# Kernel optimization log

Hardware: AMD Instinct MI355X
Metric: run time of the kernel (lower is better)

## Reference

```python
"""Interleaved hybrid decoder trunk: four pre-norm residual layers; layer i uses token mixer (i mod 4) and every layer ends with a gated ConvFFN.
Mixers: 0 multi-scale causal pooling (PoolFormer), 1 diagonal complex SSM (S5), 2 RG-LRU recurrent block (Hawk/Griffin), 3 stick-breaking attention with QK-norm.
Input x: (BATCH, SEQ, D_MODEL) float32. Output: (BATCH, SEQ, D_MODEL).
"""
import math
import jax, jax.numpy as jnp
from jax import lax

D_MODEL = 1024
BATCH = 16
SEQ = 2048
DEPTH = 4

N_MIXERS = 4
EPS = 1e-6
POOL_WINDOWS = (2, 4, 8, 16)
POOL_GROUP = D_MODEL // len(POOL_WINDOWS)
S5_GROUP = 16
S5_GROUPS = D_MODEL // S5_GROUP
S5_STATE = 64
S5_DT_MIN = 1e-3
S5_DT_MAX = 1e-1
LRU_WIDTH = D_MODEL
LRU_BLOCKS = 4
LRU_BLOCK = LRU_WIDTH // LRU_BLOCKS
LRU_CONV = 4
LRU_C = 8.0
SB_HEADS = 16
SB_HEAD_DIM = D_MODEL // SB_HEADS
SB_Q_BLOCK = 128
FFN_HIDDEN = 2816
FFN_CONV = 3


def n_layers_of(m):
    return len(range(m, DEPTH, N_MIXERS))


def rms_norm(x, g):
    xf = x.astype(jnp.float32)
    y = xf * lax.rsqrt(jnp.mean(xf * xf, axis=-1, keepdims=True) + EPS)
    return (y * g.astype(jnp.float32)).astype(x.dtype)


def causal_depthwise_conv(x, w, b):
    k_width = w.shape[0]
    seq = x.shape[1]
    xp = jnp.pad(x, ((0, 0), (k_width - 1, 0), (0, 0)))
    y = b
    for k in range(k_width):
        y = y + w[k] * xp[:, k:k + seq]
    return y


def linear_scan_combine(left, right):
    a_l, b_l = left
    a_r, b_r = right
    return a_r * a_l, a_r * b_l + b_r


def pool_mixer(x, w, b, scale):
    bsz, seq, _ = x.shape
    xf = x.astype(jnp.float32)
    cs = jnp.pad(jnp.cumsum(xf, axis=1), ((0, 0), (1, 0), (0, 0)))
    pos = jnp.arange(seq)
    groups = []
    for gi, w_len in enumerate(POOL_WINDOWS):
        c = cs[..., gi * POOL_GROUP:(gi + 1) * POOL_GROUP]
        lo = jnp.maximum(pos + 1 - w_len, 0)
        window_sum = c[:, 1:] - jnp.take(c, lo, axis=1)
        count = (pos + 1 - lo).astype(jnp.float32)[:, None]
        groups.append(window_sum / count - xf[..., gi * POOL_GROUP:(gi + 1) * POOL_GROUP])
    d = jnp.stack(groups, axis=2)
    y = jnp.einsum('bsgc,gcd->bsgd', d, w.astype(jnp.float32)).reshape(bsz, seq, D_MODEL) + b
    return (scale * y).astype(x.dtype)


def s5_mixer(x, lam_re, lam_im, log_dt, b_re, b_im, c_re, c_im, d_skip, w_out, b_out):
    f32 = jnp.float32
    bsz, seq, _ = x.shape
    xf = x.astype(f32)
    u = xf.reshape(bsz, seq, S5_GROUPS, S5_GROUP)
    lam = lax.complex(jnp.minimum(lam_re.astype(f32), -1e-4), lam_im.astype(f32))
    dt = jnp.exp(log_dt.astype(f32))[:, None]
    lam_bar = jnp.exp(lam * dt)
    b_bar = ((lam_bar - 1.0) / lam)[..., None] * lax.complex(b_re.astype(f32), b_im.astype(f32))
    bu = lax.complex(jnp.einsum('bsgh,gph->bsgp', u, jnp.real(b_bar)),
                     jnp.einsum('bsgh,gph->bsgp', u, jnp.imag(b_bar)))
    a = jnp.broadcast_to(lam_bar, (seq,) + lam_bar.shape)[None]
    _, states = lax.associative_scan(linear_scan_combine, (a, bu), axis=1)
    y = (jnp.einsum('bsgp,ghp->bsgh', jnp.real(states), c_re.astype(f32))
         - jnp.einsum('bsgp,ghp->bsgh', jnp.imag(states), c_im.astype(f32)))
    y = y.reshape(bsz, seq, D_MODEL) + d_skip.astype(f32) * xf
    y = jax.nn.gelu(y).astype(x.dtype)
    val, gate = jnp.split(y @ w_out + b_out, 2, axis=-1)
    return val * jax.nn.sigmoid(gate)


def rglru_mixer(x, w_in, conv_w, conv_b, w_a, b_a, w_x, b_x, lam, w_out):
    f32 = jnp.float32
    bsz, seq, _ = x.shape
    gate_branch, rec = jnp.split(x @ w_in, 2, axis=-1)
    rec = causal_depthwise_conv(rec, conv_w, conv_b).astype(f32)
    rb = rec.reshape(bsz, seq, LRU_BLOCKS, LRU_BLOCK)
    r = jax.nn.sigmoid(jnp.einsum('bsnc,ncd->bsnd', rb, w_a.astype(f32)).reshape(bsz, seq, LRU_WIDTH) + b_a)
    i = jax.nn.sigmoid(jnp.einsum('bsnc,ncd->bsnd', rb, w_x.astype(f32)).reshape(bsz, seq, LRU_WIDTH) + b_x)
    log_a = -LRU_C * r * jax.nn.softplus(-lam.astype(f32))
    a = jnp.exp(log_a)
    mult = jnp.sqrt(-jnp.expm1(2.0 * log_a))
    _, h = lax.associative_scan(linear_scan_combine, (a, mult * (i * rec)), axis=1)
    y = jax.nn.gelu(gate_branch.astype(f32)) * h
    return y.astype(x.dtype) @ w_out


def stick_breaking_mixer(x, w_qkv, q_g, k_g, w_o):
    bsz, seq, _ = x.shape
    q, k, v = jnp.split(x @ w_qkv, 3, axis=-1)
    to_heads = lambda t: t.reshape(bsz, seq, SB_HEADS, SB_HEAD_DIM).transpose(0, 2, 1, 3)
    q = rms_norm(to_heads(q), q_g)
    k = rms_norm(to_heads(k), k_g)
    v = to_heads(v)
    scale = 1.0 / math.sqrt(SB_HEAD_DIM)
    outs = []
    for start in range(0, seq, SB_Q_BLOCK):
        end = start + SB_Q_BLOCK
        kb, vb = k[:, :, :end], v[:, :, :end]
        z = jnp.einsum('bhtd,bhsd->bhts', q[:, :, start:end], kb).astype(jnp.float32) * scale
        t_pos = start + jnp.arange(SB_Q_BLOCK)[:, None]
        s_pos = jnp.arange(end)[None, :]
        mask = s_pos < t_pos
        log_1m_beta = jnp.where(mask, jax.nn.log_sigmoid(-z), 0.0)
        rest = lax.cumsum(log_1m_beta, axis=3, reverse=True) - log_1m_beta
        att = jnp.where(mask, jnp.exp(jax.nn.log_sigmoid(z) + rest), 0.0)
        outs.append(jnp.einsum('bhts,bhsd->bhtd', att.astype(v.dtype), vb))
    o = jnp.concatenate(outs, axis=2).transpose(0, 2, 1, 3).reshape(bsz, seq, D_MODEL)
    return o @ w_o


def conv_ffn(x, w_in, conv_w, conv_b, w_out):
    h = causal_depthwise_conv(x @ w_in, conv_w, conv_b)
    val, gate = jnp.split(h, 2, axis=-1)
    return (jax.nn.silu(gate) * val) @ w_out


def setup_inputs(seed: int = 0) -> dict:
    key = jax.random.key(seed)
    ks = iter(jax.random.split(key, 40))
    nrm = lambda shape, std: jax.random.normal(next(ks), shape, jnp.float32) * std
    gain = lambda shape: 1.0 + nrm(shape, 0.02)
    nA, nB, nC, nD = (n_layers_of(m) for m in range(N_MIXERS))
    G, P, H = S5_GROUPS, S5_STATE, S5_GROUP
    a0 = jax.random.uniform(next(ks), (nC, LRU_WIDTH), jnp.float32, 0.9, 0.999)
    return {
        "x": nrm((BATCH, SEQ, D_MODEL), 1.0),
        "norm_mix_g": gain((DEPTH, D_MODEL)),
        "norm_ffn_g": gain((DEPTH, D_MODEL)),
        "pool_w": nrm((nA, len(POOL_WINDOWS), POOL_GROUP, POOL_GROUP), POOL_GROUP ** -0.5),
        "pool_b": nrm((nA, D_MODEL), 0.01),
        "pool_scale": 1.0 + nrm((nA, D_MODEL), 0.1),
        "s5_lam_re": -0.5 + nrm((nA * 0 + nB, G, P), 0.01),
        "s5_lam_im": math.pi * jnp.arange(P, dtype=jnp.float32) + nrm((nB, G, P), 0.01),
        "s5_log_dt": jax.random.uniform(next(ks), (nB, G), jnp.float32, math.log(S5_DT_MIN), math.log(S5_DT_MAX)),
        "s5_b_re": nrm((nB, G, P, H), (2 * H) ** -0.5),
        "s5_b_im": nrm((nB, G, P, H), (2 * H) ** -0.5),
        "s5_c_re": nrm((nB, G, H, P), P ** -0.5),
        "s5_c_im": nrm((nB, G, H, P), P ** -0.5),
        "s5_d": nrm((nB, D_MODEL), 1.0),
        "s5_w_out": nrm((nB, D_MODEL, 2 * D_MODEL), D_MODEL ** -0.5),
        "s5_b_out": nrm((nB, 2 * D_MODEL), 0.01),
        "lru_w_in": nrm((nC, D_MODEL, 2 * LRU_WIDTH), D_MODEL ** -0.5),
        "lru_conv_w": nrm((nC, LRU_CONV, LRU_WIDTH), LRU_CONV ** -0.5),
        "lru_conv_b": nrm((nC, LRU_WIDTH), 0.01),
        "lru_w_a": nrm((nC, LRU_BLOCKS, LRU_BLOCK, LRU_BLOCK), LRU_BLOCK ** -0.5),
        "lru_b_a": nrm((nC, LRU_WIDTH), 0.01),
        "lru_w_x": nrm((nC, LRU_BLOCKS, LRU_BLOCK, LRU_BLOCK), LRU_BLOCK ** -0.5),
        "lru_b_x": nrm((nC, LRU_WIDTH), 0.01),
        "lru_lam": jnp.log(a0) - jnp.log1p(-a0),
        "lru_w_out": nrm((nC, LRU_WIDTH, D_MODEL), LRU_WIDTH ** -0.5),
        "sb_w_qkv": nrm((nD, D_MODEL, 3 * D_MODEL), D_MODEL ** -0.5),
        "sb_q_g": gain((nD, SB_HEAD_DIM)),
        "sb_k_g": gain((nD, SB_HEAD_DIM)),
        "sb_w_o": nrm((nD, D_MODEL, D_MODEL), D_MODEL ** -0.5),
        "ffn_w_in": nrm((DEPTH, D_MODEL, 2 * FFN_HIDDEN), D_MODEL ** -0.5),
        "ffn_conv_w": nrm((DEPTH, FFN_CONV, 2 * FFN_HIDDEN), FFN_CONV ** -0.5),
        "ffn_conv_b": nrm((DEPTH, 2 * FFN_HIDDEN), 0.01),
        "ffn_w_out": nrm((DEPTH, FFN_HIDDEN, D_MODEL), FFN_HIDDEN ** -0.5),
    }


def reference(x, norm_mix_g, norm_ffn_g,
              pool_w, pool_b, pool_scale,
              s5_lam_re, s5_lam_im, s5_log_dt, s5_b_re, s5_b_im, s5_c_re, s5_c_im, s5_d, s5_w_out, s5_b_out,
              lru_w_in, lru_conv_w, lru_conv_b, lru_w_a, lru_b_a, lru_w_x, lru_b_x, lru_lam, lru_w_out,
              sb_w_qkv, sb_q_g, sb_k_g, sb_w_o,
              ffn_w_in, ffn_conv_w, ffn_conv_b, ffn_w_out):
    for layer in range(DEPTH):
        m, j = layer % N_MIXERS, layer // N_MIXERS
        h = rms_norm(x, norm_mix_g[layer])
        if m == 0:
            y = pool_mixer(h, pool_w[j], pool_b[j], pool_scale[j])
        elif m == 1:
            y = s5_mixer(h, s5_lam_re[j], s5_lam_im[j], s5_log_dt[j], s5_b_re[j], s5_b_im[j],
                         s5_c_re[j], s5_c_im[j], s5_d[j], s5_w_out[j], s5_b_out[j])
        elif m == 2:
            y = rglru_mixer(h, lru_w_in[j], lru_conv_w[j], lru_conv_b[j], lru_w_a[j], lru_b_a[j],
                            lru_w_x[j], lru_b_x[j], lru_lam[j], lru_w_out[j])
        else:
            y = stick_breaking_mixer(h, sb_w_qkv[j], sb_q_g[j], sb_k_g[j], sb_w_o[j])
        x = x + y.astype(x.dtype)
        f = conv_ffn(rms_norm(x, norm_ffn_g[layer]), ffn_w_in[layer], ffn_conv_w[layer], ffn_conv_b[layer], ffn_w_out[layer])
        x = x + f.astype(x.dtype)
    return x
```

## Files before the change

### kernel.hip

```cpp
#include <hip/hip_runtime.h>
#include <hip/hip_cooperative_groups.h>
#include <cstdio>
#include <cstring>
namespace cg = cooperative_groups;

#define LAS __attribute__((address_space(3)))
typedef unsigned short bf16_t;
typedef short bf16x8 __attribute__((ext_vector_type(8)));
typedef short bf16x4 __attribute__((ext_vector_type(4)));
typedef float f32x4 __attribute__((ext_vector_type(4)));
typedef float f32x16 __attribute__((ext_vector_type(16)));
typedef unsigned u32x4 __attribute__((ext_vector_type(4)));
typedef unsigned u32x2 __attribute__((ext_vector_type(2)));

constexpr int T = 32768, D = 1024, SEQ = 2048, FH = 2816, F2 = 5632;
constexpr int NTHREADS = 512;
constexpr int LDS_BYTES = 147456;
constexpr int XCH_OFF = 131072, MISC_OFF = 131072 + 12288;
constexpr size_t MiB = 1u << 20;
constexpr size_t WS_WPOOL = 1 * MiB, WS_WS5 = 2 * MiB, WS_WLIN = 6 * MiB, WS_WGATE = 10 * MiB, WS_WLOUT = 11 * MiB,
                 WS_WQKV = 13 * MiB, WS_WWO = 19 * MiB, WS_WF1 = 21 * MiB, WS_WF2 = 65 * MiB,
                 WS_HN = 96 * MiB, WS_BIG = 160 * MiB, WS_RAW = 480 * MiB, WS_RAWL = 492 * MiB, WS_END = 496 * MiB;
constexpr size_t ACT = 64 * MiB;

// ... 240 lines not shown
#pragma unroll
                    for (int q = 0; q < 3; ++q) *(f32x4*)(rawu + (3 + q) * 256 + bj * 128 + clb + 4 * n) = acc[1][bj][1 + q][n];
        }
        asm volatile("s_waitcnt lgkmcnt(0)" ::: "memory"); __builtin_amdgcn_s_barrier(); __builtin_amdgcn_s_barrier(); asm volatile("" ::: "memory");
#pragma unroll
        for (int bj = 0; bj < 2; ++bj)
#pragma unroll
            for (int n = 0; n < 2; ++n) {
                const int c0 = col0 + bj * 128 + 4 * n;
                const f32x4 w0 = *(const f32x4*)(cw + c0), w1 = *(const f32x4*)(cw + D + c0), w2 = *(const f32x4*)(cw + 2 * D + c0), w3 = *(const f32x4*)(cw + 3 * D + c0), bb = *(const f32x4*)(cb + c0);
#pragma unroll
                for (int ai = 0; ai < 2; ++ai) {
                    f32x4 h1 = (f32x4){0.f, 0.f, 0.f, 0.f}, h2 = h1, h3 = h1;
                    const int pb = ai * 2 + wr - 1;
                    if (pb >= 0 && fr == 0) { const LAS float* xp = xch + (pb * 3) * 256 + bj * 128 + clb + 4 * n; h1 = *(const LAS f32x4*)(xp); h2 = *(const LAS f32x4*)(xp + 256); h3 = *(const LAS f32x4*)(xp + 512); }
                    float o[4][4];
#pragma unroll
                    for (int j = 0; j < 4; ++j) {
                        const float v0 = acc[ai][bj][0][n][j], v1 = acc[ai][bj][1][n][j], v2 = acc[ai][bj][2][n][j], v3 = acc[ai][bj][3][n][j];
                        const float p3 = dpp_upd<0x111>(h3[j], v3), p2 = dpp_upd<0x111>(h2[j], v2), p1 = dpp_upd<0x111>(h1[j], v1);
                        o[0][j] = bb[j] + w3[j] * v0 + w2[j] * p3 + w1[j] * p2 + w0[j] * p1;
                        o[1][j] = bb[j] + w3[j] * v1 + w2[j] * v0 + w1[j] * p3 + w0[j] * p2;
                        o[2][j] = bb[j] + w3[j] * v2 + w2[j] * v1 + w1[j] * v0 + w0[j] * p3;
                        o[3][j] = bb[j] + w3[j] * v3 + w2[j] * v2 + w1[j] * v1 + w0[j] * v0; }
#pragma unroll
                    for (int m = 0; m < 4; ++m) *(u32x2*)(REC + (size_t)(row0 + ai * 128 + m) * D + c0) = (u32x2){cvt_pk_bf16(o[m][0], o[m][1]), cvt_pk_bf16(o[m][2], o[m][3])};
                }
            }
    }
};
struct EpiGates {
    static constexpr bool PERM = true, ROWPERM = false;
    const bf16_t* REC; bf16_t* LA; bf16_t* BV; const float* b_a; const float* b_x; const float* lam;
    __device__ __forceinline__ void operator()(AccRef acc, const Unit& u, int wr, int wc, int fr, int fq) const {
        const int row0 = u.pm * 256 + wr * 64 + fr, col0 = u.pn * 128 + wc * 32 + 8 * fq;
        u32x4 rws[2][4];
#pragma unroll
        for (int ai = 0; ai < 2; ++ai)
#pragma unroll
            for (int m = 0; m < 4; ++m) rws[ai][m] = *(const u32x4*)(REC + (size_t)(row0 + ai * 128 + m * 16) * D + col0);
#pragma unroll
        for (int n = 0; n < 2; ++n) {
            const f32x4 ba = *(const f32x4*)(b_a + col0 + 4 * n), bx = *(const f32x4*)(b_x + col0 + 4 * n), l = *(const f32x4*)(lam + col0 + 4 * n);
            f32x4 k8;
#pragma unroll
            for (int j = 0; j < 4; ++j) k8[j] = -8.0f * __logf(1.0f + __expf(-l[j]));
#pragma unroll
            for (int ai = 0; ai < 2; ++ai)
#pragma unroll
                for (int m = 0; m < 4; ++m) { const size_t off = (size_t)(row0 + ai * 128 + m * 16) * D + col0 + 4 * n;
                    float lo[4], bo[4];
#pragma unroll
                    for (int j = 0; j < 4; ++j) { const unsigned w = rws[ai][m][2 * n + (j >> 1)]; const float rec = (j & 1) ? bfhi(w) : bflo(w);
                        const float r = sigmoidf_(acc[ai][0][m][n][j] + ba[j]), ig = sigmoidf_(acc[ai][1][m][n][j] + bx[j]);
                        const float la = k8[j] * r; const float mult = __builtin_sqrtf(1.0f - __expf(2.0f * la));
                        lo[j] = la; bo[j] = mult * ig * rec; }
                    *(u32x2*)(LA + off) = (u32x2){cvt_pk_bf16(lo[0], lo[1]), cvt_pk_bf16(lo[2], lo[3])}; *(u32x2*)(BV + off) = (u32x2){cvt_pk_bf16(bo[0], bo[1]), cvt_pk_bf16(bo[2], bo[3])}; }
        }
    }
};
struct EpiQKV {
    static constexpr bool PERM = true, ROWPERM = false;
    bf16_t* QKV; const float* qg; const float* kg;
    __device__ __forceinline__ void operator()(AccRef acc, const Unit& u, int wr, int wc, int fr, int fq) const {
        const int which = u.pn >> 2, row0 = u.pm * 256 + wr * 64 + fr, col0 = (u.pn & 3) * 256 + wc * 64 + 8 * fq;
        bf16_t* dst = QKV + (size_t)which * ((size_t)T * D);
        f32x4 gv[2][2];
#pragma unroll
        for (int bj = 0; bj < 2; ++bj)
#pragma unroll
            for (int n = 0; n < 2; ++n) { const f32x4 a = *(const f32x4*)(qg + 32 * bj + 8 * fq + 4 * n), b = *(const f32x4*)(kg + 32 * bj + 8 * fq + 4 * n);
                gv[bj][n] = which == 0 ? a : (which == 1 ? b : (f32x4){1.f, 1.f, 1.f, 1.f}); }
#pragma unroll
        for (int ai = 0; ai < 2; ++ai)
#pragma unroll
            for (int m = 0; m < 4; ++m) {
                float sc = 1.0f;
                if (which < 2) { float ss = 0.f;
#pragma unroll
                    for (int bj = 0; bj < 2; ++bj)
#pragma unroll
                        for (int n = 0; n < 2; ++n) { const f32x4 v = acc[ai][bj][m][n]; ss += (v[0] * v[0] + v[1] * v[1]) + (v[2] * v[2] + v[3] * v[3]); }
                    ss += __shfl_xor(ss, 16); ss += __shfl_xor(ss, 32);
                    sc = rsqrtf(ss * (1.0f / 64.0f) + 1e-6f) * (which == 0 ? 0.125f : 1.0f); }
                bf16_t* rp = dst + (size_t)(row0 + ai * 128 + m * 16) * D + col0;
#pragma unroll
                for (int bj = 0; bj < 2; ++bj) { const f32x4 v0 = acc[ai][bj][m][0] * gv[bj][0] * sc, v1 = acc[ai][bj][m][1] * gv[bj][1] * sc;
                    u32x4 w; w.x = cvt_pk_bf16(v0[0], v0[1]); w.y = cvt_pk_bf16(v0[2], v0[3]); w.z = cvt_pk_bf16(v1[0], v1[1]); w.w = cvt_pk_bf16(v1[2], v1[3]);
                    *(u32x4*)(rp + bj * 32) = w; } }
    }
};
struct EpiFfn1 {
    static constexpr bool PERM = true, ROWPERM = true;
    bf16_t* Aout; const float* cw; const float* cb; float* raw; LAS float* xch;
    __device__ __forceinline__ void operator()(AccRef acc, const Unit& u, int wr, int wc, int fr, int fq) const {
        const int clb = 32 * wc + 8 * fq;
        f32x4 cwv[2][8];
        { const float* cv = cw + 128 * u.pn + clb; const float* cg = cv + FH; const float* bp = cb + 128 * u.pn + clb;
          cwv[0][0] = *(const f32x4*)(cv); cwv[0][1] = *(const f32x4*)(cv + F2); cwv[0][2] = *(const f32x4*)(cv + 2 * F2); cwv[0][3] = *(const f32x4*)(bp);
          cwv[0][4] = *(const f32x4*)(cg); cwv[0][5] = *(const f32x4*)(cg + F2); cwv[0][6] = *(const f32x4*)(cg + 2 * F2); cwv[0][7] = *(const f32x4*)(bp + FH); }
        if (fr == 15) {
#pragma unroll
            for (int ai = 0; ai < 2; ++ai)
#pragma unroll
                for (int bj = 0; bj < 2; ++bj)
#pragma unroll
                    for (int n = 0; n < 2; ++n) { *(LAS f32x4*)(xch + ((ai * 2 + wr) * 2 + 0) * 256 + bj * 128 + clb + 4 * n) = acc[ai][bj][2][n]; *(LAS f32x4*)(xch + ((ai * 2 + wr) * 2 + 1) * 256 + bj * 128 + clb + 4 * n) = acc[ai][bj][3][n]; }
        }
        float* rawu = raw + (size_t)(u.pm * 22 + u.pn) * 1024;
        if (wr == 0 && fr == 0) {
#pragma unroll
            for (int bj = 0; bj < 2; ++bj)
#pragma unroll
                for (int n = 0; n < 2; ++n) { *(f32x4*)(rawu + 0 * 256 + bj * 128 + clb + 4 * n) = acc[0][bj][0][n]; *(f32x4*)(rawu + 1 * 256 + bj * 128 + clb + 4 * n) = acc[0][bj][1][n]; }
        }
        if (wr == 1 && fr == 15) {
#pragma unroll
            for (int bj = 0; bj < 2; ++bj)
#pragma unroll
                for (int n = 0; n < 2; ++n) { *(f32x4*)(rawu + 2 * 256 + bj * 128 + clb + 4 * n) = acc[1][bj][2][n]; *(f32x4*)(rawu + 3 * 256 + bj * 128 + clb + 4 * n) = acc[1][bj][3][n]; }
        }
        asm volatile("s_waitcnt lgkmcnt(0)" ::: "memory"); __builtin_amdgcn_s_barrier(); __builtin_amdgcn_s_barrier(); asm volatile("" ::: "memory");
        const int hc0 = 128 * u.pn + clb, row0 = u.pm * 256 + wr * 64 + 4 * fr;
#pragma unroll
        for (int n = 0; n < 2; ++n) {
            const f32x4 w0v = cwv[n][0], w1v = cwv[n][1], w2v = cwv[n][2], bvv = cwv[n][3], w0g = cwv[n][4], w1g = cwv[n][5], w2g = cwv[n][6], bvg = cwv[n][7];
#pragma unroll
            for (int ai = 0; ai < 2; ++ai) {
                if (n == 0 && ai == 0) {
                    asm volatile("" ::: "memory");
                    const float* cv = cw + hc0 + 4; const float* cg = cv + FH; const float* bp = cb + hc0 + 4;
                    cwv[1][0] = *(const f32x4*)(cv); cwv[1][1] = *(const f32x4*)(cv + F2); cwv[1][2] = *(const f32x4*)(cv + 2 * F2); cwv[1][3] = *(const f32x4*)(bp);
                    cwv[1][4] = *(const f32x4*)(cg); cwv[1][5] = *(const f32x4*)(cg + F2); cwv[1][6] = *(const f32x4*)(cg + 2 * F2); cwv[1][7] = *(const f32x4*)(bp + FH);
                    asm volatile("" ::: "memory"); }
                f32x4 h2v = (f32x4){0.f, 0.f, 0.f, 0.f}, h3v = h2v, h2g = h2v, h3g = h2v;
                const int pb = ai * 2 + wr - 1;
                if (pb >= 0 && fr == 0) { const LAS float* xp = xch + (pb * 2) * 256 + clb + 4 * n;
                    h2v = *(const LAS f32x4*)(xp); h3v = *(const LAS f32x4*)(xp + 256); h2g = *(const LAS f32x4*)(xp + 128); h3g = *(const LAS f32x4*)(xp + 256 + 128); }
                float o[4][4];
#pragma unroll
                for (int j = 0; j < 4; ++j) {
                    const float v0 = acc[ai][0][0][n][j], v1 = acc[ai][0][1][n][j], v2 = acc[ai][0][2][n][j], v3 = acc[ai][0][3][n][j];
                    const float g0 = acc[ai][1][0][n][j], g1 = acc[ai][1][1][n][j], g2 = acc[ai][1][2][n][j], g3 = acc[ai][1][3][n][j];
                    const float pv3 = dpp_upd<0x111>(h3v[j], v3), pv2 = dpp_upd<0x111>(h2v[j], v2), pg3 = dpp_upd<0x111>(h3g[j], g3), pg2 = dpp_upd<0x111>(h2g[j], g2);
                    const float hv0 = bvv[j] + w2v[j] * v0 + w1v[j] * pv3 + w0v[j] * pv2, hv1 = bvv[j] + w2v[j] * v1 + w1v[j] * v0 + w0v[j] * pv3;
                    const float hv2 = bvv[j] + w2v[j] * v2 + w1v[j] * v1 + w0v[j] * v0, hv3 = bvv[j] + w2v[j] * v3 + w1v[j] * v2 + w0v[j] * v1;
                    const float hg0 = bvg[j] + w2g[j] * g0 + w1g[j] * pg3 + w0g[j] * pg2, hg1 = bvg[j] + w2g[j] * g1 + w1g[j] * g0 + w0g[j] * pg3;
                    const float hg2 = bvg[j] + w2g[j] * g2 + w1g[j] * g1 + w0g[j] * g0, hg3 = bvg[j] + w2g[j] * g3 + w1g[j] * g2 + w0g[j] * g1;
                    o[0][j] = hg0 * sigmoidf_(hg0) * hv0; o[1][j] = hg1 * sigmoidf_(hg1) * hv1; o[2][j] = hg2 * sigmoidf_(hg2) * hv2; o[3][j] = hg3 * sigmoidf_(hg3) * hv3; }
#pragma unroll
                for (int m = 0; m < 4; ++m) { u32x2 w; w.x = cvt_pk_bf16(o[m][0], o[m][1]); w.y = cvt_pk_bf16(o[m][2], o[m][3]);
                    *(u32x2*)(Aout + (size_t)(row0 + ai * 128 + m) * FH + hc0 + 4 * n) = w; } } }
    }
};

#define XB_TMO      128
#define XB_XCNT(j)  (256  + 64 * (j))
#define XB_XSUB(j)  (1280 + 64 * (j))
#define XB_XGEN(j)  (2304 + 64 * (j))
#define XB_TOP      3328
#define XB_TOPGEN   3392
#define XCD_BAR_WORDS 3456
#define XB_SPIN_CAP (1u << 24)
__device__ __forceinline__ unsigned xb_ld(unsigned* p)              { return __hip_atomic_load(p, __ATOMIC_RELAXED, __HIP_MEMORY_SCOPE_AGENT); }
__device__ __forceinline__ unsigned xb_add(unsigned* p, unsigned v) { return __hip_atomic_fetch_add(p, v, __ATOMIC_RELAXED, __HIP_MEMORY_SCOPE_AGENT); }
__device__ __forceinline__ unsigned xb_xcc_id() { return (unsigned)__builtin_amdgcn_s_getreg((3 << 11) | 20) & 0xFu; }
#define XB_SPIN(cond, bar) do { unsigned _sp = 0; while (cond) { __builtin_amdgcn_s_sleep(1); \
// ... 205 lines not shown
        const float o = hg * sigmoidf_(hg) * hv;
        Aout[(size_t)(pm * 256 + rr) * FH + hc] = (bf16_t)(cvt_pk_bf16(o, 0.f) & 0xffffu);
    }
}

__device__ __forceinline__ void s5_phase(const Params& P, const bf16_t* hn, bf16_t* ys, LAS unsigned char* lds) {
    const int tid__ = otid(); const int lane = tid__ & 63, wave = tid__ >> 6;
    if (wave >= 4) { weights_phase(P, (LAS float*)(lds + 65536 + (wave - 4) * 8448), lane, P.nitems_a, P.nitems, blockIdx.x * 4 + (wave - 4), gridDim.x * 4); return; }
    LAS unsigned* S = (LAS unsigned*)(lds + wave * 8704);
    const float* lam_re = P.in[6]; const float* lam_im = P.in[7]; const float* log_dt = P.in[8]; const float* b_re = P.in[9]; const float* b_im = P.in[10];
    const float* c_re = P.in[11]; const float* c_im = P.in[12]; const float* dsk = P.in[13];
    const int c32 = lane & 31, hf = lane >> 5, c16 = lane & 15, q4 = lane >> 4;
    for (int unit = blockIdx.x * 4 + wave; unit < 1024; unit += gridDim.x * 4) {
        const int b = unit >> 6, g = unit & 63;
        const float dt = expf(log_dt[g]);
        float ar, ai;
        { const float lr = fminf(lam_re[g * 64 + lane], -1e-4f), li = lam_im[g * 64 + lane]; const float er = expf(lr * dt); ar = er * cosf(li * dt); ai = er * sinf(li * dt); }
        bf16x8 Bre[2], Bim[2];
#pragma unroll
        for (int pb = 0; pb < 2; ++pb) {
            const int pp = pb * 32 + c32;
            const float lr = fminf(lam_re[g * 64 + pp], -1e-4f), li = lam_im[g * 64 + pp]; const float er = expf(lr * dt);
            const float nr = er * cosf(li * dt) - 1.0f, ni = er * sinf(li * dt), dd = lr * lr + li * li;
            const float cr = (nr * lr + ni * li) / dd, ci = (ni * lr - nr * li) / dd;
            const float* br = b_re + (size_t)(g * 64 + pp) * 16 + 8 * hf; const float* bi = b_im + (size_t)(g * 64 + pp) * 16 + 8 * hf;
            unsigned wr_[4], wi_[4];
#pragma unroll
            for (int i = 0; i < 4; ++i) { const float r0 = br[2 * i], i0 = bi[2 * i], r1 = br[2 * i + 1], i1 = bi[2 * i + 1];
                wr_[i] = cvt_pk_bf16(cr * r0 - ci * i0, cr * r1 - ci * i1); wi_[i] = cvt_pk_bf16(cr * i0 + ci * r0, cr * i1 + ci * r1); }
            Bre[pb] = __builtin_bit_cast(bf16x8, (u32x4){wr_[0], wr_[1], wr_[2], wr_[3]}); Bim[pb] = __builtin_bit_cast(bf16x8, (u32x4){wi_[0], wi_[1], wi_[2], wi_[3]});
        }
        bf16x8 Cf[4];
#pragma unroll
        for (int kb = 0; kb < 4; ++kb) { const int p0 = kb * 16 + 4 * q4; const float* cr = c_re + (size_t)(g * 16 + c16) * 64 + p0; const float* ci = c_im + (size_t)(g * 16 + c16) * 64 + p0;
            Cf[kb] = __builtin_bit_cast(bf16x8, (u32x4){cvt_pk_bf16(cr[0], -ci[0]), cvt_pk_bf16(cr[1], -ci[1]), cvt_pk_bf16(cr[2], -ci[2]), cvt_pk_bf16(cr[3], -ci[3])}); }
        float dk[4];
#pragma unroll
        for (int r = 0; r < 4; ++r) dk[r] = dsk[g * 16 + 4 * q4 + r];
        float sr = 0.f, si = 0.f;
        const bf16_t* hb = hn + (size_t)b * SEQ * D + g * 16; bf16_t* yb = ys + (size_t)b * SEQ * D + g * 16;
        bf16x8 ufn = *(const bf16x8*)(hb + (size_t)c32 * D + 8 * hf);
        u32x2 uwn[2];
#pragma unroll
        for (int tb = 0; tb < 2; ++tb) uwn[tb] = *(const u32x2*)(hb + (size_t)(tb * 16 + c16) * D + 4 * q4);
        for (int c = 0; c < SEQ / 32; ++c) {
            const int t0 = c * 32;
            const bf16x8 uf = ufn; const u32x2 uwc[2] = {uwn[0], uwn[1]};
            { const int tn = (c + 1 < SEQ / 32) ? t0 + 32 : t0;
              ufn = *(const bf16x8*)(hb + (size_t)(tn + c32) * D + 8 * hf);
#pragma unroll
              for (int tb = 0; tb < 2; ++tb) uwn[tb] = *(const u32x2*)(hb + (size_t)(tn + tb * 16 + c16) * D + 4 * q4); }
            const f32x16 z16 = {0.f, 0.f, 0.f, 0.f, 0.f, 0.f, 0.f, 0.f, 0.f, 0.f, 0.f, 0.f, 0.f, 0.f, 0.f, 0.f};
            f32x16 r0 = __builtin_amdgcn_mfma_f32_32x32x16_bf16(uf, Bre[0], z16, 0, 0, 0), r1 = __builtin_amdgcn_mfma_f32_32x32x16_bf16(uf, Bre[1], z16, 0, 0, 0);
            f32x16 i0 = __builtin_amdgcn_mfma_f32_32x32x16_bf16(uf, Bim[0], z16, 0, 0, 0), i1 = __builtin_amdgcn_mfma_f32_32x32x16_bf16(uf, Bim[1], z16, 0, 0, 0);
#pragma unroll
            for (int q = 0; q < 4; ++q) {
                float xr[8], xi[8];
#pragma unroll
                for (int i = 0; i < 4; ++i) {
                    auto pr = __builtin_amdgcn_permlane32_swap(__float_as_uint(r0[4 * q + i]), __float_as_uint(r1[4 * q + i]), false, false);
                    auto pi = __builtin_amdgcn_permlane32_swap(__float_as_uint(i0[4 * q + i]), __float_as_uint(i1[4 * q + i]), false, false);
                    xr[i] = __uint_as_float(pr[0]); xr[4 + i] = __uint_as_float(pr[1]); xi[i] = __uint_as_float(pi[0]); xi[4 + i] = __uint_as_float(pi[1]); }
#pragma unroll
                for (int i = 0; i < 8; ++i) { const float nr = ar * sr - ai * si + xr[i], ni = ar * si + ai * sr + xi[i]; sr = nr; si = ni;
                    S[(8 * q + i) * 68 + lane] = cvt_pk_bf16(sr, si); }
            }
            asm volatile("" ::: "memory");
#pragma unroll
            for (int tb = 0; tb < 2; ++tb) {
                f32x4 y = (f32x4){0.f, 0.f, 0.f, 0.f};
#pragma unroll
                for (int kb = 0; kb < 4; ++kb) { const bf16x8 sf = __builtin_bit_cast(bf16x8, *(const LAS u32x4*)(S + (tb * 16 + c16) * 68 + kb * 16 + 4 * q4));
                    y = __builtin_amdgcn_mfma_f32_16x16x32_bf16(Cf[kb], sf, y, 0, 0, 0); }
                const size_t off = (size_t)(t0 + tb * 16 + c16) * D + 4 * q4;
                const u32x2 uw = uwc[tb];
                const float u0 = bflo(uw.x), u1 = bfhi(uw.x), u2 = bflo(uw.y), u3 = bfhi(uw.y);
                u32x2 w; w.x = cvt_pk_bf16(gelu_tanh(y[0] + dk[0] * u0), gelu_tanh(y[1] + dk[1] * u1)); w.y = cvt_pk_bf16(gelu_tanh(y[2] + dk[2] * u2), gelu_tanh(y[3] + dk[3] * u3));
                *(u32x2*)(yb + off) = w;
            }
        }
    }
}

__device__ __forceinline__ void attn_phase(const bf16_t* Q, const bf16_t* Kb, const bf16_t* V, bf16_t* VT, bf16_t* O, LAS unsigned char* lds) {
    const int tid__ = otid(); const int lane = tid__ & 63, wave = tid__ >> 6, c32 = lane & 31, hf = lane >> 5;
    for (int bh = blockIdx.x; bh < 256; bh += gridDim.x) {
        const int b = bh >> 4, h = bh & 15;
        bf16_t* vtw = VT + (size_t)(b * 16 + h) * 64 * SEQ;
        {
            LAS bf16_t* scr = (LAS bf16_t*)(lds + wave * 8704);
            for (int st = wave * 4; st < wave * 4 + 4; ++st) {
                const int s0 = st * 64;
#pragma unroll
                for (int j = 0; j < 8; ++j) { const int i = (lane >> 3) + 8 * j, c = lane & 7;
                    const u32x4 w = *(const u32x4*)(V + (size_t)(b * SEQ + s0 + i) * D + h * 64 + 8 * c);
                    *(LAS u32x2*)(scr + i * 68 + 8 * c) = (u32x2){w.x, w.y}; *(LAS u32x2*)(scr + i * 68 + 8 * c + 4) = (u32x2){w.z, w.w}; }
                asm volatile("s_waitcnt lgkmcnt(0)" ::: "memory");
#pragma unroll
                for (int j = 0; j < 8; ++j) { const int d = (lane >> 3) + 8 * j, c = lane & 7;
                    unsigned short e[8];
#pragma unroll
                    for (int k = 0; k < 8; ++k) e[k] = scr[(8 * c + k) * 68 + d];
                    u32x4 w; w.x = e[0] | ((unsigned)e[1] << 16); w.y = e[2] | ((unsigned)e[3] << 16); w.z = e[4] | ((unsigned)e[5] << 16); w.w = e[6] | ((unsigned)e[7] << 16);
                    *(u32x4*)(vtw + (size_t)d * SEQ + s0 + 8 * c) = w; }
                asm volatile("s_waitcnt lgkmcnt(0)" ::: "memory");
            }
            asm volatile("s_waitcnt vmcnt(0)" ::: "memory"); __syncthreads();
        }
        const bf16_t* vtb = vtw;
        for (int it = 0; it < 8; ++it) {
            const int qb = wave * 8 + it, t0 = qb * 32;
            const bf16_t* qp = Q + (size_t)(b * SEQ + t0 + c32) * D + h * 64 + 8 * hf;
            bf16x8 qf[4];
#pragma unroll
            for (int kd = 0; kd < 4; ++kd) qf[kd] = *(const bf16x8*)(qp + 16 * kd);
            f32x16 o0 = {0.f, 0.f, 0.f, 0.f, 0.f, 0.f, 0.f, 0.f, 0.f, 0.f, 0.f, 0.f, 0.f, 0.f, 0.f, 0.f}, o1 = o0;
            float R = 0.f;
            bf16x8 kfn[4];
            { const bf16_t* kp = Kb + (size_t)(b * SEQ + qb * 32 + c32) * D + h * 64 + 8 * hf;
#pragma unroll
              for (int kd = 0; kd < 4; ++kd) kfn[kd] = *(const bf16x8*)(kp + 16 * kd); }
            for (int kt = qb; kt >= 0; --kt) {
                const int s0 = kt * 32;
                f32x16 z = {0.f, 0.f, 0.f, 0.f, 0.f, 0.f, 0.f, 0.f, 0.f, 0.f, 0.f, 0.f, 0.f, 0.f, 0.f, 0.f};
#pragma unroll
                for (int kd = 0; kd < 4; ++kd) z = __builtin_amdgcn_mfma_f32_32x32x16_bf16(kfn[kd], qf[kd], z, 0, 0, 0);
                { const int sn = kt > 0 ? s0 - 32 : s0;
                  const bf16_t* kp = Kb + (size_t)(b * SEQ + sn + c32) * D + h * 64 + 8 * hf;
#pragma unroll
                  for (int kd = 0; kd < 4; ++kd) kfn[kd] = *(const bf16x8*)(kp + 16 * kd); }
                bf16x8 vf[2][2];
#pragma unroll
                for (int db = 0; db < 2; ++db)
#pragma unroll
                    for (int ks = 0; ks < 2; ++ks) { const bf16_t* vp = vtb + (size_t)(db * 32 + c32) * SEQ + s0 + 16 * ks + 4 * hf;
                        const u32x2 a = *(const u32x2*)vp, c = *(const u32x2*)(vp + 8); vf[db][ks] = __builtin_bit_cast(bf16x8, (u32x4){a.x, a.y, c.x, c.y}); }
                float L[16], lg[16];
                const bool diag = (kt == qb);
#pragma unroll
                for (int r = 0; r < 16; ++r) { const float zz = z[r]; const float sp = fmaxf(zz, 0.f) + __logf(1.0f + __expf(-fabsf(zz)));
                    const int sl = 8 * (r >> 2) + 4 * hf + (r & 3); const bool valid = !diag || (sl < c32);
                    L[r] = valid ? -sp : 0.f; lg[r] = valid ? zz - sp : -1e30f; }
                float bs[4], pbs[4];
#pragma unroll
                for (int q = 0; q < 4; ++q) { bs[q] = (L[4 * q] + L[4 * q + 1]) + (L[4 * q + 2] + L[4 * q + 3]); pbs[q] = __shfl_xor(bs[q], 32); }
                float after = R; float att[16];
#pragma unroll
                for (int q = 3; q >= 0; --q) {
                    const float off = after + (hf == 0 ? pbs[q] : 0.f);
                    const float e3 = off, e2 = e3 + L[4 * q + 3], e1 = e2 + L[4 * q + 2], e0 = e1 + L[4 * q + 1];
                    att[4 * q + 3] = __expf(lg[4 * q + 3] + e3); att[4 * q + 2] = __expf(lg[4 * q + 2] + e2); att[4 * q + 1] = __expf(lg[4 * q + 1] + e1); att[4 * q] = __expf(lg[4 * q] + e0);
                    after += bs[q] + pbs[q];
                }
                R = after;
#pragma unroll
                for (int ks = 0; ks < 2; ++ks) {
                    const bf16x8 pf = __builtin_bit_cast(bf16x8, (u32x4){cvt_pk_bf16(att[8 * ks], att[8 * ks + 1]), cvt_pk_bf16(att[8 * ks + 2], att[8 * ks + 3]), cvt_pk_bf16(att[8 * ks + 4], att[8 * ks + 5]), cvt_pk_bf16(att[8 * ks + 6], att[8 * ks + 7])});
                    o0 = __builtin_amdgcn_mfma_f32_32x32x16_bf16(vf[0][ks], pf, o0, 0, 0, 0); o1 = __builtin_amdgcn_mfma_f32_32x32x16_bf16(vf[1][ks], pf, o1, 0, 0, 0); }
                if (__all(R < -120.0f)) break;
            }
            bf16_t* op = O + (size_t)(b * SEQ + t0 + c32) * D + h * 64 + 4 * hf;
#pragma unroll
            for (int q = 0; q < 4; ++q) {
                u32x2 w0; w0.x = cvt_pk_bf16(o0[4 * q], o0[4 * q + 1]); w0.y = cvt_pk_bf16(o0[4 * q + 2], o0[4 * q + 3]); *(u32x2*)(op + 8 * q) = w0;
                u32x2 w1; w1.x = cvt_pk_bf16(o1[4 * q], o1[4 * q + 1]); w1.y = cvt_pk_bf16(o1[4 * q + 2], o1[4 * q + 3]); *(u32x2*)(op + 32 + 8 * q) = w1; }
        }
    }
}


__global__ void __launch_bounds__(NTHREADS, 2) fwd_megakernel(Params P) {
    extern __shared__ __attribute__((aligned(16))) unsigned char lds_raw[];
    LAS unsigned char* lds = (LAS unsigned char*)lds_raw;
    cg::grid_group grid = cg::this_grid();
    unsigned char* ws = P.ws;
    bf16_t* HN = (bf16_t*)(ws + WS_HN);
    bf16_t* B0 = (bf16_t*)(ws + WS_BIG); bf16_t* B1 = (bf16_t*)(ws + WS_BIG + ACT); bf16_t* B2 = (bf16_t*)(ws + WS_BIG + 2 * ACT); bf16_t* B3 = (bf16_t*)(ws + WS_BIG + 3 * ACT); bf16_t* B4 = (bf16_t*)(ws + WS_BIG + 4 * ACT);
    float* RAW = (float*)(ws + WS_RAW);
    float* X = P.out;
    const int G = gridDim.x, bx = blockIdx.x;
    pg8::StaticOrder S;
    volatile LAS unsigned* MISC = (volatile LAS unsigned*)(lds + MISC_OFF);
    if (threadIdx.x < 2) MISC[threadIdx.x] = 0u;
    __syncthreads();
    const XcdBarrier bar = xcd_barrier_post((unsigned*)ws, MISC);
    grid.sync();
#define SYNC() xcd_barrier(bar)

    { const int tid__ = otid(); const int lane = tid__ & 63, wave = tid__ >> 6;
      weights_phase(P, (LAS float*)(lds + wave * 8448), lane, 0, P.nitems_a, blockIdx.x * 8 + wave, gridDim.x * 8); }
    rmsnorm_phase(P.in[0], P.in[1], HN);
    SYNC();
#define FFN_BLOCK(layer, LASTSYNC) do { \
        rmsnorm_phase(X, P.in[2] + (layer) * D, HN); \
        SYNC(); \
        const float* cw = P.in[30] + (size_t)(layer) * 3 * F2; const float* cb = P.in[31] + (size_t)(layer) * F2; \
        { pg8::Gemm g{HN, (const bf16_t*)(ws + WS_WF1) + (size_t)(layer) * F2 * D, T, F2, 1024, D, D, 0, 0}; S.init(T, F2, G, bx); \
          EpiFfn1 E{B0, cw, cb, RAW, (LAS float*)(lds + XCH_OFF)}; pg8::gemm_phase(lds, g, S, E); } \
        SYNC(); \
        { pg8::Gemm g{B0, (const bf16_t*)(ws + WS_WF2) + (size_t)(layer) * D * FH, T, 1024, FH, FH, FH, 0, 0}; S.init(T, 1024, G, bx); \
          { Unit fu; int lastpm = -1; for (int i = 0; S.next(i, fu); ++i) if (fu.pm != lastpm) { ffn_fix_panel(RAW, cw, cb, B0, fu.pm); lastpm = fu.pm; } } \
          asm volatile("s_waitcnt vmcnt(0)" ::: "memory"); __syncthreads(); \
          EpiRes E{X, X, nullptr, nullptr}; pg8::gemm_phase(lds, g, S, E); } \
        if (LASTSYNC) SYNC(); } while (0)

    pool_phase(HN, B0);
    SYNC();
    { pg8::Gemm g{B0, (const bf16_t*)(ws + WS_WPOOL), T, 1024, 256, D, 256, 0, 512}; S.init(T, 1024, G, bx);
      EpiRes E{P.in[0], X, P.in[5], P.in[4]}; pg8::gemm_phase(lds, g, S, E); }
    SYNC();
    FFN_BLOCK(0, true);
    rmsnorm_phase(X, P.in[1] + 1 * D, HN);
    SYNC();
    s5_phase(P, HN, B0, lds);
    SYNC();
    { pg8::Gemm g{B0, (const bf16_t*)(ws + WS_WS5), T, 2048, 1024, D, D, 0, 0}; S.init(T, 2048, G, bx);
      EpiGateRes E{X, P.in[15]}; pg8::gemm_phase(lds, g, S, E); }
    SYNC();
    FFN_BLOCK(1, true);
    rmsnorm_phase(X, P.in[1] + 2 * D, HN);
    SYNC();
    { pg8::Gemm g{HN, (const bf16_t*)(ws + WS_WLIN), T, 2048, 1024, D, D, 0, 0}; S.init(T, 2048, G, bx);
      EpiLruIn E{B0, B2, P.in[17], P.in[18], (float*)(ws + WS_RAWL), (LAS float*)(lds + XCH_OFF)}; pg8::gemm_phase(lds, g, S, E); }
    SYNC();
    { pg8::Gemm g{B2, (const bf16_t*)(ws + WS_WGATE), T, 2048, 256, D, 256, 1, 512}; S.init(T, 2048, G, bx);
      { Unit fu; int lastpm = -1; for (int i = 0; S.next(i, fu); ++i) if (fu.pm != lastpm) { lru_fix_panel((const float*)(ws + WS_RAWL), P.in[17], P.in[18], B2, fu.pm); lastpm = fu.pm; } }
      asm volatile("s_waitcnt vmcnt(0)" ::: "memory"); __syncthreads();
      EpiGates E{B2, B3, B4, P.in[20], P.in[22], P.in[23]}; pg8::gemm_phase(lds, g, S, E); }
    SYNC();
    lruscan_phase(B3, B4, B0, lds);
    SYNC();
    { pg8::Gemm g{B0, (const bf16_t*)(ws + WS_WLOUT), T, 1024, 1024, D, D, 0, 0}; S.init(T, 1024, G, bx);
      EpiRes E{X, X, nullptr, nullptr}; pg8::gemm_phase(lds, g, S, E); }
    SYNC();
    FFN_BLOCK(2, true);
    rmsnorm_phase(X, P.in[1] + 3 * D, HN);
    SYNC();
    { pg8::Gemm g{HN, (const bf16_t*)(ws + WS_WQKV), T, 3072, 1024, D, D, 0, 0}; S.init(T, 3072, G, bx);
      EpiQKV E{B0, P.in[26], P.in[27]}; pg8::gemm_phase(lds, g, S, E); }
    SYNC();
    attn_phase(B0, B1, B2, B3, B4, lds);
    SYNC();
    { pg8::Gemm g{B4, (const bf16_t*)(ws + WS_WWO), T, 1024, 1024, D, D, 0, 0}; S.init(T, 1024, G, bx);
      EpiRes E{X, X, nullptr, nullptr}; pg8::gemm_phase(lds, g, S, E); }
    SYNC();
    FFN_BLOCK(3, false);
}

extern "C" void kernel_launch(void* const* d_in, const int* in_sizes, int n_in, void* d_out, int out_size, void* d_ws, size_t ws_size, hipStream_t stream) {
    static int grid = 0;
    if (grid == 0) {
        if (n_in != 33 || out_size != T * D || ws_size < WS_END) { fprintf(stderr, "kernel_launch: unexpected shapes (n_in %d out %d ws %zu)\n", n_in, out_size, ws_size); grid = -1; return; }
        int dev = 0, cus = 0, per_cu = 0;
        (void)hipGetDevice(&dev); (void)hipDeviceGetAttribute(&cus, hipDeviceAttributeMultiprocessorCount, dev);
        if (hipFuncSetAttribute((const void*)fwd_megakernel, hipFuncAttributeMaxDynamicSharedMemorySize, LDS_BYTES) != hipSuccess) { fprintf(stderr, "kernel_launch: hipFuncSetAttribute failed\n"); grid = -1; return; }
        (void)hipOccupancyMaxActiveBlocksPerMultiprocessor(&per_cu, (const void*)fwd_megakernel, NTHREADS, LDS_BYTES);
        (void)hipGetLastError();
        if (per_cu < 1) per_cu = 1;
        grid = cus * per_cu;
        if (grid > 256) grid = 256;
    }
    if (grid < 0) return;
    Params p; memset(&p, 0, sizeof(p));
    for (int i = 0; i < 33; ++i) p.in[i] = (const float*)d_in[i];
    p.out = (float*)d_out; p.ws = (unsigned char*)d_ws;
    unsigned char* ws = (unsigned char*)d_ws;
    int nj = 0, items = 0;
    auto add = [&](const float* src, bf16_t* dst, int K, int ld, int nrows, int map, int hh) {
        Job& j = p.jobs[nj++]; j.src = src; j.dst = dst; j.K = K; j.ld = ld; j.nrows = nrows; j.map = map; j.hh = hh; j.item0 = items; items += (K / 64) * (nrows / 32); };
    for (int l = 0; l < 2; ++l) add(p.in[29] + (size_t)l * D * F2, (bf16_t*)(ws + WS_WF1) + (size_t)l * F2 * D, 1024, F2, F2, 1, FH);
    for (int l = 0; l < 2; ++l) add(p.in[32] + (size_t)l * FH * D, (bf16_t*)(ws + WS_WF2) + (size_t)l * D * FH, FH, D, D, 0, 0);
    for (int gI = 0; gI < 4; ++gI) add(p.in[3] + (size_t)gI * 65536, (bf16_t*)(ws + WS_WPOOL) + (size_t)gI * 65536, 256, 256, 256, 0, 0);
    add(p.in[14], (bf16_t*)(ws + WS_WS5), 1024, 2048, 2048, 1, 1024);
    p.nitems_a = items;
    for (int l = 2; l < 4; ++l) add(p.in[29] + (size_t)l * D * F2, (bf16_t*)(ws + WS_WF1) + (size_t)l * F2 * D, 1024, F2, F2, 1, FH);
    for (int l = 2; l < 4; ++l) add(p.in[32] + (size_t)l * FH * D, (bf16_t*)(ws + WS_WF2) + (size_t)l * D * FH, FH, D, D, 0, 0);
    add(p.in[16], (bf16_t*)(ws + WS_WLIN), 1024, 2048, 2048, 0, 0);
    for (int pn = 0; pn < 8; ++pn) for (int bj = 0; bj < 2; ++bj)
        add((bj ? p.in[21] : p.in[19]) + (size_t)(pn >> 1) * 65536 + (pn & 1) * 128, (bf16_t*)(ws + WS_WGATE) + (size_t)(pn * 256 + bj * 128) * 256, 256, 256, 128, 0, 0);
    add(p.in[24], (bf16_t*)(ws + WS_WLOUT), 1024, 1024, 1024, 0, 0);
    add(p.in[25], (bf16_t*)(ws + WS_WQKV), 1024, 3072, 3072, 2, 0);
    add(p.in[28], (bf16_t*)(ws + WS_WWO), 1024, 1024, 1024, 0, 0);
    p.nitems = items;
    if (hipMemsetAsync(d_ws, 0, 16384, stream) != hipSuccess) { fprintf(stderr, "kernel_launch: memset failed\n"); return; }
    void* args[] = {&p};
    hipError_t e = hipLaunchCooperativeKernel((const void*)fwd_megakernel, dim3(grid), dim3(NTHREADS), args, LDS_BYTES, stream);
    if (e != hipSuccess) fprintf(stderr, "cooperative launch failed: %s (grid %d)\n", hipGetErrorString(e), grid);
}
```

Before: 4.033 ms.

## Rework stick-breaking attention with multiplicative probabilities, fragment-ordered K/V, dynamic query scheduling

The stick-breaking inner loop moves from log space (softplus plus exp per element) to multiplicative space using exp2 and a reciprocal sigmoid. The Q scale is folded with log2(e) so exp2 can be used directly. K and V are pre-permuted into an MFMA-fragment-contiguous layout so each lane does one coalesced 16-byte load. Query blocks are now handed out through an LDS atomic counter, largest first, to balance the causal workload across waves. The early exit now triggers on the running product reaching exactly zero, so more tiles may be processed before breaking. The product formulation also carries underflow and precision risk.

```diff
diff --git a/kernel.hip b/kernel.hip
--- a/kernel.hip
+++ b/kernel.hip
@@ -346,7 +346,7 @@
 #pragma unroll
                         for (int n = 0; n < 2; ++n) { const f32x4 v = acc[ai][bj][m][n]; ss += (v[0] * v[0] + v[1] * v[1]) + (v[2] * v[2] + v[3] * v[3]); }
                     ss += __shfl_xor(ss, 16); ss += __shfl_xor(ss, 32);
-                    sc = rsqrtf(ss * (1.0f / 64.0f) + 1e-6f) * (which == 0 ? 0.125f : 1.0f); }
+                    sc = rsqrtf(ss * (1.0f / 64.0f) + 1e-6f) * (which == 0 ? 0.18033688011112042f : 1.0f); }
                 bf16_t* rp = dst + (size_t)(row0 + ai * 128 + m * 16) * D + col0;
 #pragma unroll
                 for (int bj = 0; bj < 2; ++bj) { const f32x4 v0 = acc[ai][bj][m][0] * gv[bj][0] * sc, v1 = acc[ai][bj][m][1] * gv[bj][1] * sc;
@@ -718,11 +718,14 @@
     }
 }
 
-__device__ __forceinline__ void attn_phase(const bf16_t* Q, const bf16_t* Kb, const bf16_t* V, bf16_t* VT, bf16_t* O, LAS unsigned char* lds) {
+__device__ __forceinline__ void attn_phase(const bf16_t* Q, const bf16_t* Kb, const bf16_t* V, bf16_t* VT, bf16_t* KF, bf16_t* O, LAS unsigned char* lds, unsigned* ctr) {
     const int tid__ = otid(); const int lane = tid__ & 63, wave = tid__ >> 6, c32 = lane & 31, hf = lane >> 5;
     for (int bh = blockIdx.x; bh < 256; bh += gridDim.x) {
         const int b = bh >> 4, h = bh & 15;
         bf16_t* vtw = VT + (size_t)(b * 16 + h) * 64 * SEQ;
+        __syncthreads();
+        if (tid__ == 0) *ctr = 0u;
+        bf16_t* kfw = KF + (size_t)(b * 16 + h) * 64 * SEQ;
         {
             LAS bf16_t* scr = (LAS bf16_t*)(lds + wave * 8704);
             for (int st = wave * 4; st < wave * 4 + 4; ++st) {
@@ -733,67 +736,71 @@
                     *(LAS u32x2*)(scr + i * 68 + 8 * c) = (u32x2){w.x, w.y}; *(LAS u32x2*)(scr + i * 68 + 8 * c + 4) = (u32x2){w.z, w.w}; }
                 asm volatile("s_waitcnt lgkmcnt(0)" ::: "memory");
 #pragma unroll
-                for (int j = 0; j < 8; ++j) { const int d = (lane >> 3) + 8 * j, c = lane & 7;
+                for (int blk = 0; blk < 8; ++blk) { const int t32 = blk >> 2, db = (blk >> 1) & 1, ks = blk & 1;
                     unsigned short e[8];
 #pragma unroll
-                    for (int k = 0; k < 8; ++k) e[k] = scr[(8 * c + k) * 68 + d];
+                    for (int k = 0; k < 8; ++k) e[k] = scr[(32 * t32 + 16 * ks + 8 * (k >> 2) + 4 * hf + (k & 3)) * 68 + db * 32 + c32];
                     u32x4 w; w.x = e[0] | ((unsigned)e[1] << 16); w.y = e[2] | ((unsigned)e[3] << 16); w.z = e[4] | ((unsigned)e[5] << 16); w.w = e[6] | ((unsigned)e[7] << 16);
-                    *(u32x4*)(vtw + (size_t)d * SEQ + s0 + 8 * c) = w; }
+                    *(u32x4*)(vtw + (size_t)((((st * 2 + t32) * 2 + db) * 2 + ks) * 64 + lane) * 8) = w; }
                 asm volatile("s_waitcnt lgkmcnt(0)" ::: "memory");
             }
+            for (int kt = wave * 8; kt < wave * 8 + 8; ++kt) {
+#pragma unroll
+                for (int kd = 0; kd < 4; ++kd) { const u32x4 w = *(const u32x4*)(Kb + (size_t)(b * SEQ + kt * 32 + c32) * D + h * 64 + 16 * kd + 8 * hf);
+                    *(u32x4*)(kfw + (size_t)((kt * 4 + kd) * 64 + lane) * 8) = w; } }
             asm volatile("s_waitcnt vmcnt(0)" ::: "memory"); __syncthreads();
         }
         const bf16_t* vtb = vtw;
-        for (int it = 0; it < 8; ++it) {
-            const int qb = wave * 8 + it, t0 = qb * 32;
+        for (;;) {
+            unsigned uq = 0u;
+            if (lane == 0) uq = atomicAdd(ctr, 1u);
+            uq = (unsigned)__builtin_amdgcn_readfirstlane((int)uq);
+            if (uq >= 64u) break;
+            const int qb = 63 - (int)uq, t0 = qb * 32;
             const bf16_t* qp = Q + (size_t)(b * SEQ + t0 + c32) * D + h * 64 + 8 * hf;
             bf16x8 qf[4];
 #pragma unroll
             for (int kd = 0; kd < 4; ++kd) qf[kd] = *(const bf16x8*)(qp + 16 * kd);
             f32x16 o0 = {0.f, 0.f, 0.f, 0.f, 0.f, 0.f, 0.f, 0.f, 0.f, 0.f, 0.f, 0.f, 0.f, 0.f, 0.f, 0.f}, o1 = o0;
-            float R = 0.f;
+            float Pc = 1.0f;
             bf16x8 kfn[4];
-            { const bf16_t* kp = Kb + (size_t)(b * SEQ + qb * 32 + c32) * D + h * 64 + 8 * hf;
-#pragma unroll
-              for (int kd = 0; kd < 4; ++kd) kfn[kd] = *(const bf16x8*)(kp + 16 * kd); }
+#pragma unroll
+            for (int kd = 0; kd < 4; ++kd) kfn[kd] = *(const bf16x8*)(kfw + (size_t)((qb * 4 + kd) * 64 + lane) * 8);
             for (int kt = qb; kt >= 0; --kt) {
-                const int s0 = kt * 32;
                 f32x16 z = {0.f, 0.f, 0.f, 0.f, 0.f, 0.f, 0.f, 0.f, 0.f, 0.f, 0.f, 0.f, 0.f, 0.f, 0.f, 0.f};
 #pragma unroll
                 for (int kd = 0; kd < 4; ++kd) z = __builtin_amdgcn_mfma_f32_32x32x16_bf16(kfn[kd], qf[kd], z, 0, 0, 0);
-                { const int sn = kt > 0 ? s0 - 32 : s0;
-                  const bf16_t* kp = Kb + (size_t)(b * SEQ + sn + c32) * D + h * 64 + 8 * hf;
-#pragma unroll
-                  for (int kd = 0; kd < 4; ++kd) kfn[kd] = *(const bf16x8*)(kp + 16 * kd); }
+                { const int ktn = kt > 0 ? kt - 1 : kt;
+#pragma unroll
+                  for (int kd = 0; kd < 4; ++kd) kfn[kd] = *(const bf16x8*)(kfw + (size_t)((ktn * 4 + kd) * 64 + lane) * 8); }
                 bf16x8 vf[2][2];
 #pragma unroll
                 for (int db = 0; db < 2; ++db)
 #pragma unroll
-                    for (int ks = 0; ks < 2; ++ks) { const bf16_t* vp = vtb + (size_t)(db * 32 + c32) * SEQ + s0 + 16 * ks + 4 * hf;
-                        const u32x2 a = *(const u32x2*)vp, c = *(const u32x2*)(vp + 8); vf[db][ks] = __builtin_bit_cast(bf16x8, (u32x4){a.x, a.y, c.x, c.y}); }
-                float L[16], lg[16];
-                const bool diag = (kt == qb);
-#pragma unroll
-                for (int r = 0; r < 16; ++r) { const float zz = z[r]; const float sp = fmaxf(zz, 0.f) + __logf(1.0f + __expf(-fabsf(zz)));
-                    const int sl = 8 * (r >> 2) + 4 * hf + (r & 3); const bool valid = !diag || (sl < c32);
-                    L[r] = valid ? -sp : 0.f; lg[r] = valid ? zz - sp : -1e30f; }
-                float bs[4], pbs[4];
-#pragma unroll
-                for (int q = 0; q < 4; ++q) { bs[q] = (L[4 * q] + L[4 * q + 1]) + (L[4 * q + 2] + L[4 * q + 3]); pbs[q] = __shfl_xor(bs[q], 32); }
-                float after = R; float att[16];
+                    for (int ks = 0; ks < 2; ++ks) vf[db][ks] = *(const bf16x8*)(vtb + (size_t)((((kt * 2 + db) * 2 + ks) * 64) + lane) * 8);
+                float be[16], om[16];
+#pragma unroll
+                for (int r = 0; r < 16; ++r) { const float e = __builtin_amdgcn_exp2f(-fmaxf(z[r], -80.0f)); be[r] = __builtin_amdgcn_rcpf(1.0f + e); om[r] = e * be[r]; }
+                if (kt == qb) {
+#pragma unroll
+                    for (int r = 0; r < 16; ++r) { const int sl = 8 * (r >> 2) + 4 * hf + (r & 3); const bool valid = sl < c32; be[r] = valid ? be[r] : 0.f; om[r] = valid ? om[r] : 1.0f; } }
+                float bp[4], pbp[4];
+#pragma unroll
+                for (int q = 0; q < 4; ++q) { bp[q] = (om[4 * q] * om[4 * q + 1]) * (om[4 * q + 2] * om[4 * q + 3]); pbp[q] = __shfl_xor(bp[q], 32); }
+                float after = Pc; float att[16];
 #pragma unroll
                 for (int q = 3; q >= 0; --q) {
-                    const float off = after + (hf == 0 ? pbs[q] : 0.f);
-                    const float e3 = off, e2 = e3 + L[4 * q + 3], e1 = e2 + L[4 * q + 2], e0 = e1 + L[4 * q + 1];
-                    att[4 * q + 3] = __expf(lg[4 * q + 3] + e3); att[4 * q + 2] = __expf(lg[4 * q + 2] + e2); att[4 * q + 1] = __expf(lg[4 * q + 1] + e1); att[4 * q] = __expf(lg[4 * q] + e0);
-                    after += bs[q] + pbs[q];
+                    const float off = hf == 0 ? after * pbp[q] : after;
+                    const float e3 = off, e2 = e3 * om[4 * q + 3], e1 = e2 * om[4 * q + 2], e0 = e1 * om[4 * q + 1];
+                    att[4 * q + 3] = be[4 * q + 3] * e3; att[4 * q + 2] = be[4 * q + 2] * e2; att[4 * q + 1] = be[4 * q + 1] * e1; att[4 * q] = be[4 * q] * e0;
+                    after *= bp[q] * pbp[q];
                 }
-                R = after;
+                Pc = after;
 #pragma unroll
                 for (int ks = 0; ks < 2; ++ks) {
                     const bf16x8 pf = __builtin_bit_cast(bf16x8, (u32x4){cvt_pk_bf16(att[8 * ks], att[8 * ks + 1]), cvt_pk_bf16(att[8 * ks + 2], att[8 * ks + 3]), cvt_pk_bf16(att[8 * ks + 4], att[8 * ks + 5]), cvt_pk_bf16(att[8 * ks + 6], att[8 * ks + 7])});
                     o0 = __builtin_amdgcn_mfma_f32_32x32x16_bf16(vf[0][ks], pf, o0, 0, 0, 0); o1 = __builtin_amdgcn_mfma_f32_32x32x16_bf16(vf[1][ks], pf, o1, 0, 0, 0); }
-                if (__all(R < -120.0f)) break;
+                if (__all(Pc == 0.0f)) break;
             }
             bf16_t* op = O + (size_t)(b * SEQ + t0 + c32) * D + h * 64 + 4 * hf;
 #pragma unroll
@@ -803,7 +810,6 @@
         }
     }
 }
-
 
 __global__ void __launch_bounds__(NTHREADS, 2) fwd_megakernel(Params P) {
     extern __shared__ __attribute__((aligned(16))) unsigned char lds_raw[];
@@ -875,7 +881,7 @@
     { pg8::Gemm g{HN, (const bf16_t*)(ws + WS_WQKV), T, 3072, 1024, D, D, 0, 0}; S.init(T, 3072, G, bx);
       EpiQKV E{B0, P.in[26], P.in[27]}; pg8::gemm_phase(lds, g, S, E); }
     SYNC();
-    attn_phase(B0, B1, B2, B3, B4, lds);
+    attn_phase(B0, B1, B2, B3, HN, B4, lds, (unsigned*)(lds_raw + MISC_OFF + 20));
     SYNC();
     { pg8::Gemm g{B4, (const bf16_t*)(ws + WS_WWO), T, 1024, 1024, D, D, 0, 0}; S.init(T, 1024, G, bx);
       EpiRes E{X, X, nullptr, nullptr}; pg8::gemm_phase(lds, g, S, E); }
```

New measurement: 3.915 ms. 2.9% less time.
